# Kernel tuning notes

Measured on AMD Instinct MI355X. Metric: run time of the kernel, lower is better.

## Reference

```python
"""Hybrid decoder layer (Griffin-style gated parallel merge of three token mixers + squared-ReLU MLP).

Inputs:  x (BATCH, SEQ, D_MODEL) float32 residual stream, mem (BATCH, MEM_LEN, D_MODEL) float32 memory tokens,
         positions (BATCH, SEQ) int32 absolute token positions (used by rotary), plus per-layer parameters
         stacked along a leading DEPTH axis.
Output:  (BATCH, SEQ, D_MODEL) residual stream after DEPTH layers.

Per layer:
  h = RMSNorm(x)
  z = h @ W_in   (one combined projection; columns partitioned among: gMLP u|v, MLA q-latent | kv-latent | shared rope key,
                  memory cross-attention queries, and three per-channel branch gates)
  branch A: chunked causal gMLP spatial gating  u * (tril(W_s) v + b)  over 128-position chunks, 4 channel groups
  branch B: multi-head latent attention (low-rank q and kv, decoupled shared rotary key), QK-norm, causal
  branch C: cross-attention (4 heads) into RMSNorm(mem), QK-norm
  each branch -> its own projection to D_MODEL; merged = sum_b sigmoid(gate_b) * y_b ; x += merged @ W_out
  x += relu(RMSNorm(x) @ W1)^2 @ W2
"""
import math
import jax, jax.numpy as jnp
from jax import lax

D_MODEL = 1024
BATCH = 32
SEQ = 2048
DEPTH = 1

MEM_LEN = 256
MEM_HEADS = 4
MEM_HEAD_DIM = 128
GM_WIDTH = D_MODEL // 2
GM_CHUNK = 128
GM_GROUPS = 4
GM_GROUP_W = GM_WIDTH // GM_GROUPS
MLA_HEADS = 8
MLA_NOPE = 128
MLA_ROPE = 64
MLA_V = 128
Q_LORA = 384
KV_LORA = 256
ROPE_BASE = 10000.0
Q_BLOCK = 128
D_FF = 4 * D_MODEL
N_BRANCH = 3
EPS = 1e-6
W_GM = 2 * GM_WIDTH
W_MLA = Q_LORA + KV_LORA + MLA_ROPE
W_MEMQ = MEM_HEADS * MEM_HEAD_DIM
W_GATE = N_BRANCH * D_MODEL
W_IN_COLS = W_GM + W_MLA + W_MEMQ + W_GATE


def rmsnorm(x, g):
    xf = x.astype(jnp.float32)
    y = xf * lax.rsqrt(jnp.mean(xf * xf, axis=-1, keepdims=True) + EPS)
    return (y * g.astype(jnp.float32)).astype(x.dtype)


def layernorm(x, g, b):
    xf = x.astype(jnp.float32)
    mu = jnp.mean(xf, axis=-1, keepdims=True)
    xc = xf - mu
    y = xc * lax.rsqrt(jnp.mean(xc * xc, axis=-1, keepdims=True) + EPS)
    return (y * g.astype(jnp.float32) + b.astype(jnp.float32)).astype(x.dtype)


def rope_tables(positions):
    inv_freq = ROPE_BASE ** (-jnp.arange(0, MLA_ROPE, 2, dtype=jnp.float32) / MLA_ROPE)
    ang = positions.astype(jnp.float32)[..., None] * inv_freq
    return jnp.cos(ang), jnp.sin(ang)


def apply_rope(x, cos, sin):
    x1, x2 = jnp.split(x.astype(jnp.float32), 2, axis=-1)
    return jnp.concatenate([x1 * cos - x2 * sin, x2 * cos + x1 * sin], axis=-1).astype(x.dtype)


def gmlp_branch(z_u, z_v, g_ln, b_ln, w_s, b_s):
    B, S, _ = z_u.shape
    u = jax.nn.gelu(z_u)
    v = layernorm(jax.nn.gelu(z_v), g_ln, b_ln)
    v5 = v.reshape(B, S // GM_CHUNK, GM_CHUNK, GM_GROUPS, GM_GROUP_W)
    w_causal = jnp.tril(w_s).astype(v.dtype)
    mixed = jnp.einsum('gts,bnsgw->bntgw', w_causal, v5) + b_s.T[:, :, None].astype(v.dtype)
    return u * mixed.reshape(B, S, GM_WIDTH)


def mla_branch(c_q, c_kv, k_pe, cos, sin, g_cq, w_uq, g_ckv, w_ukv,
               g_q_nope, g_q_pe, g_k_nope, g_k_pe):
    B, S, _ = c_q.shape
    q = (rmsnorm(c_q, g_cq) @ w_uq).reshape(B, S, MLA_HEADS, MLA_NOPE + MLA_ROPE)
    q_nope, q_pe = q[..., :MLA_NOPE], q[..., MLA_NOPE:]
    kv = (rmsnorm(c_kv, g_ckv) @ w_ukv).reshape(B, S, MLA_HEADS, MLA_NOPE + MLA_V)
    k_nope, v = kv[..., :MLA_NOPE], kv[..., MLA_NOPE:]
    q_nope = rmsnorm(q_nope, g_q_nope)
    k_nope = rmsnorm(k_nope, g_k_nope)
    q_pe = apply_rope(rmsnorm(q_pe, g_q_pe), cos[:, :, None, :], sin[:, :, None, :])
    k_pe = apply_rope(rmsnorm(k_pe, g_k_pe), cos, sin)
    scale = 1.0 / math.sqrt(MLA_NOPE + MLA_ROPE)
    nb = S // Q_BLOCK
    qn_b = q_nope.reshape(B, nb, Q_BLOCK, MLA_HEADS, MLA_NOPE).transpose(1, 0, 2, 3, 4)
    qp_b = q_pe.reshape(B, nb, Q_BLOCK, MLA_HEADS, MLA_ROPE).transpose(1, 0, 2, 3, 4)
    key_pos = jnp.arange(S)

    def block(args):
        qn, qp, i = args
        s = (jnp.einsum('bqhd,bkhd->bhqk', qn, k_nope)
             + jnp.einsum('bqhd,bkd->bhqk', qp, k_pe)).astype(jnp.float32) * scale
        q_pos = i * Q_BLOCK + jnp.arange(Q_BLOCK)
        s = jnp.where((q_pos[:, None] >= key_pos[None, :])[None, None], s, -jnp.inf)
        p = jax.nn.softmax(s, axis=-1).astype(v.dtype)
        return jnp.einsum('bhqk,bkhd->bqhd', p, v)

    out = lax.map(block, (qn_b, qp_b, jnp.arange(nb)))
    return out.transpose(1, 0, 2, 3, 4).reshape(B, S, MLA_HEADS * MLA_V)


def memory_branch(q_m, mem, g_mem, w_mem_kv, g_mq, g_mk):
    B, S, _ = q_m.shape
    M = mem.shape[1]
    q = rmsnorm(q_m.reshape(B, S, MEM_HEADS, MEM_HEAD_DIM), g_mq)
    kv = (rmsnorm(mem, g_mem) @ w_mem_kv).reshape(B, M, 2, MEM_HEADS, MEM_HEAD_DIM)
    k = rmsnorm(kv[:, :, 0], g_mk)
    v = kv[:, :, 1]
    s = jnp.einsum('bshd,bmhd->bhsm', q, k).astype(jnp.float32) / math.sqrt(MEM_HEAD_DIM)
    p = jax.nn.softmax(s, axis=-1).astype(v.dtype)
    return jnp.einsum('bhsm,bmhd->bshd', p, v).reshape(B, S, MEM_HEADS * MEM_HEAD_DIM)


def setup_inputs(seed: int = 0) -> dict:
    key = jax.random.key(seed)
    ks = iter(jax.random.split(key, 40))

    def w(shape, fan_in):
        return jax.random.normal(next(ks), (DEPTH,) + shape, jnp.float32) * (fan_in ** -0.5)

    def gain(n):
        return 1.0 + 0.02 * jax.random.normal(next(ks), (DEPTH, n), jnp.float32)

    x = jax.random.normal(next(ks), (BATCH, SEQ, D_MODEL), jnp.float32)
    mem = jax.random.normal(next(ks), (BATCH, MEM_LEN, D_MODEL), jnp.float32)
    offset = jax.random.randint(next(ks), (BATCH, 1), 0, 4096, dtype=jnp.int32)
    positions = (offset + jnp.arange(SEQ, dtype=jnp.int32)[None, :]).astype(jnp.int32)
    return {
        "x": x,
        "mem": mem,
        "positions": positions,
        "g_mix": gain(D_MODEL),
        "w_in": w((D_MODEL, W_IN_COLS), D_MODEL),
        "g_cq": gain(Q_LORA),
        "w_uq": w((Q_LORA, MLA_HEADS * (MLA_NOPE + MLA_ROPE)), Q_LORA),
        "g_ckv": gain(KV_LORA),
        "w_ukv": w((KV_LORA, MLA_HEADS * (MLA_NOPE + MLA_V)), KV_LORA),
        "g_q_nope": gain(MLA_NOPE),
        "g_q_pe": gain(MLA_ROPE),
        "g_k_nope": gain(MLA_NOPE),
        "g_k_pe": gain(MLA_ROPE),
        "g_gm_ln": gain(GM_WIDTH),
        "b_gm_ln": 0.02 * jax.random.normal(next(ks), (DEPTH, GM_WIDTH), jnp.float32),
        "w_spatial": w((GM_GROUPS, GM_CHUNK, GM_CHUNK), GM_CHUNK),
        "b_spatial": 1.0 + 0.02 * jax.random.normal(next(ks), (DEPTH, GM_GROUPS, GM_CHUNK), jnp.float32),
        "g_mem": gain(D_MODEL),
        "w_mem_kv": w((D_MODEL, 2 * MEM_HEADS * MEM_HEAD_DIM), D_MODEL),
        "g_mq": gain(MEM_HEAD_DIM),
        "g_mk": gain(MEM_HEAD_DIM),
        "w_o_gm": w((GM_WIDTH, D_MODEL), GM_WIDTH),
        "w_o_mla": w((MLA_HEADS * MLA_V, D_MODEL), MLA_HEADS * MLA_V),
        "w_o_mem": w((MEM_HEADS * MEM_HEAD_DIM, D_MODEL), MEM_HEADS * MEM_HEAD_DIM),
        "w_out": w((D_MODEL, D_MODEL), D_MODEL),
        "g_ffn": gain(D_MODEL),
        "w_ff1": w((D_MODEL, D_FF), D_MODEL),
        "w_ff2": w((D_FF, D_MODEL), D_FF),
    }


def reference(x, mem, positions, g_mix, w_in, g_cq, w_uq, g_ckv, w_ukv,
              g_q_nope, g_q_pe, g_k_nope, g_k_pe, g_gm_ln, b_gm_ln, w_spatial, b_spatial,
              g_mem, w_mem_kv, g_mq, g_mk, w_o_gm, w_o_mla, w_o_mem, w_out,
              g_ffn, w_ff1, w_ff2):
    cos, sin = rope_tables(positions)
    split_at = [GM_WIDTH, W_GM, W_GM + Q_LORA, W_GM + Q_LORA + KV_LORA,
                W_GM + W_MLA, W_GM + W_MLA + W_MEMQ]
    for l in range(DEPTH):
        h = rmsnorm(x, g_mix[l])
        z = h @ w_in[l]
        z_u, z_v, c_q, c_kv, k_pe, q_m, z_g = jnp.split(z, split_at, axis=-1)
        y_gm = gmlp_branch(z_u, z_v, g_gm_ln[l], b_gm_ln[l], w_spatial[l], b_spatial[l]) @ w_o_gm[l]
        y_mla = mla_branch(c_q, c_kv, k_pe, cos, sin, g_cq[l], w_uq[l], g_ckv[l], w_ukv[l],
                           g_q_nope[l], g_q_pe[l], g_k_nope[l], g_k_pe[l]) @ w_o_mla[l]
        y_mem = memory_branch(q_m, mem, g_mem[l], w_mem_kv[l], g_mq[l], g_mk[l]) @ w_o_mem[l]
        gates = jax.nn.sigmoid(z_g).reshape(z_g.shape[:-1] + (N_BRANCH, D_MODEL))
        merged = gates[..., 0, :] * y_gm + gates[..., 1, :] * y_mla + gates[..., 2, :] * y_mem
        x = x + merged @ w_out[l]
        h2 = rmsnorm(x, g_ffn[l])
        x = x + jnp.square(jax.nn.relu(h2 @ w_ff1[l])) @ w_ff2[l]
    return x
```

## Files before the change

### kernel.hip

```cpp
#include <hip/hip_runtime.h>
#include <hip/hip_cooperative_groups.h>
#include <cstdio>
#include <cstdint>
namespace cg = cooperative_groups;
namespace pg8 {
#define PG8_LAS __attribute__((address_space(3)))
typedef unsigned short bf16_t;
typedef short bf16x8 __attribute__((ext_vector_type(8)));
typedef float f32x4 __attribute__((ext_vector_type(4)));
typedef unsigned u32x4 __attribute__((ext_vector_type(4)));
constexpr int BM = 256, BK = 64, HALF = 128, HTB = HALF * BK * 2  , STAGE_BYTES = 8 * HTB, NXCD = 8, WGM = 8;

__host__ __device__ __forceinline__ int lds_byte(int r, int c) { const int st = (r >> 4) * 2 + (c >> 5), rr = r & 15, cc = c & 31, ob = rr * 64 + cc * 2; return st * 1024 + (ob ^ (((ob >> 9) & 1) << 5)); }
__host__ __device__ __forceinline__ void stage_rc(int b, int& R, int& C) { const int st = b / 1024, sb = b % 1024, swz = sb ^ (((sb >> 9) & 1) << 5); R = (st >> 1) * 16 + swz / 64; C = (st & 1) * 32 + (swz % 64) / 2; }
__host__ __device__ __forceinline__ int perm32(int rho) { const int n = rho >> 4, i = rho & 15; return 8 * (i >> 2) + 4 * n + (i & 3); }

struct Unit { int pm, pn; };
struct Gemm { const bf16_t* A; const bf16_t* Bt; int M, N, K, lda; };

struct StaticOrder {
    int nM, nN, nwg, G, c;
    __host__ __device__ void init(int M, int N, int G_, int c_) { nM = M / BM; nN = N / BM; nwg = nM * nN; G = G_; c = c_; }
    __host__ __device__ bool next(int i, Unit& u) const {
        const long L = (long)i * G + c; if (L >= nwg) return false;
// ... 197 lines not shown
#pragma unroll
        for (int m = 0; m < 4; ++m)
#pragma unroll
            for (int bj = 0; bj < 2; ++bj) { if (bj < bj_lo) continue; float v[8]; ACC8(v, ai, bj, m, 1.0f); const float s = ssq8(v);
                if (fq == 0) P[(ai * 128 + m * 16 + rowl0) * 8 + bj * 4 + wc] = s; }
    EPI_BAR();
    float rs[8]; row_scales<NS>(rsp, rs_inv, grow0, rs);
    float g8[8];
    if (ROPE) { const int p0 = ch >> 1;
#pragma unroll
        for (int e = 0; e < 8; ++e) g8[e] = gain[(e & 1) * 32 + p0 + (e >> 1)] * oscale;
    } else { ld8f(gain + ch, g8);
#pragma unroll
        for (int e = 0; e < 8; ++e) g8[e] *= oscale; }
    f32x4 cs[4][2];
#define CS_LOAD(itn) do { const size_t gn_ = (size_t)(grow0 + ((itn) >> 2) * 128 + ((itn) & 3) * 16); cs[(itn) & 3][0] = *(const f32x4*)(rope + gn_ * 64 + ch); cs[(itn) & 3][1] = *(const f32x4*)(rope + gn_ * 64 + ch + 4); } while (0)
    if (ROPE) { CS_LOAD(0); CS_LOAD(1); CS_LOAD(2); CS_LOAD(3); }
#pragma unroll
    for (int it = 0; it < 8; ++it) { const int ai = it >> 2, m = it & 3, rl = ai * 128 + m * 16 + rowl0; const size_t grow = (size_t)(grow0 + ai * 128 + m * 16);
        __builtin_amdgcn_sched_barrier(0);
#pragma unroll
        for (int bj = 0; bj < 2; ++bj) { if (bj < bj_lo) continue;
            const f32x4 p4 = *(const LAS f32x4*)(P + rl * 8 + bj * 4);
            const float tot = ((GS == 128) ? (p4[0] + p4[1]) + (p4[2] + p4[3]) : (wc < 2 ? p4[0] + p4[1] : p4[2] + p4[3])) * rs[it] * rs[it];
            const float r = __builtin_amdgcn_rsqf(tot * (1.0f / GS) + EPSN) * rs[it];
            float v[8]; ACC8(v, ai, bj, m, r);
#pragma unroll
            for (int e = 0; e < 8; ++e) v[e] *= g8[e];
            if (ROPE) { const f32x4 c0 = cs[it & 3][0], c1 = cs[it & 3][1]; const float cv[8] = {c0[0], c0[1], c0[2], c0[3], c1[0], c1[1], c1[2], c1[3]};
#pragma unroll
                for (int k = 0; k < 4; ++k) { const float a = v[2 * k], b = v[2 * k + 1], c = cv[2 * k], sn = cv[2 * k + 1]; v[2 * k] = a * c - b * sn; v[2 * k + 1] = b * c + a * sn; } }
            st8(dst + grow * ld + bj * 128 + cl0, v); }
        __builtin_amdgcn_sched_barrier(0); if (ROPE && it + 4 < 8) CS_LOAD(it + 4); __builtin_amdgcn_sched_barrier(0); }
#undef CS_LOAD
}

enum { K_Z = 0, K_MEMKV, K_Q, K_KV, K_OUT, K_WOUT, K_FF1, K_FF2 };
template <int KIND> struct Epi {
    static constexpr bool PERM = true, AFTER_DRAIN = false;
    Bag b; int br;
    DI void operator()(const AccT& acc, const pg8::Unit& u, int wr, int wc, int fr_in, int fq_in) const {
        int ln_; asm volatile("v_mbcnt_lo_u32_b32 %0, -1, 0\n\tv_mbcnt_hi_u32_b32 %0, -1, %0" : "=v"(ln_));
        const int fr = ln_ & 15, fq = ln_ >> 4; (void)fr_in; (void)fq_in;
        const int grow0 = u.pm * 256 + wr * 64 + fr, cl0 = wc * 32 + 8 * fq, pn = u.pn, tc0 = pn * 256 + cl0;
#define IT_AI (it >> 2)
#define IT_M (it & 3)
#define IT_ROW ((size_t)(grow0 + (it >> 2) * 128 + (it & 3) * 16))
#define ITLOOP _Pragma("unroll") for (int it = 0; it < 8; ++it)
#define BJLOOP _Pragma("unroll") for (int bj = 0; bj < 2; ++bj)
#define SBE() __builtin_amdgcn_sched_barrier(0)
        if (KIND == K_Z) {
            float rs[8]; row_scales<0>(b.rstd_x, 0.f, grow0, rs);
            if (pn < 4) { bf16_t* dst = (pn < 2 ? b.zU : b.zV) + (pn & 1) * 256 + cl0;
                ITLOOP { BJLOOP { float v[8]; ACC8(v, IT_AI, bj, IT_M, rs[it]);
#pragma unroll
                    for (int e = 0; e < 8; ++e) v[e] = gelu_t(v[e]);
                    st8(dst + IT_ROW * 512 + bj * 128, v); } SBE(); }
            } else if (pn == 4 || pn == 6) { bf16_t* dst = (pn == 4 ? b.zCQ : b.zCKV) + cl0; const int ld = (pn == 4) ? 512 : 256; float* sq = (pn == 4) ? b.ssq_cq : b.ssq_ckv;
                ITLOOP { float s = 0.f; BJLOOP { float v[8]; ACC8(v, IT_AI, bj, IT_M, rs[it]); s += ssq8(v); st8(dst + IT_ROW * ld + bj * 128, v); } if (fq == 0) __hip_atomic_fetch_add(sq + IT_ROW, s, __ATOMIC_RELAXED, __HIP_MEMORY_SCOPE_AGENT); SBE(); }
            } else if (pn == 5) {
                ITLOOP { float v[8]; ACC8(v, IT_AI, 0, IT_M, rs[it]); const float s = ssq8(v); st8(b.zCQ + IT_ROW * 512 + 256 + cl0, v); if (fq == 0) __hip_atomic_fetch_add(b.ssq_cq + IT_ROW, s, __ATOMIC_RELAXED, __HIP_MEMORY_SCOPE_AGENT); SBE(); }
                headnorm<64, true, 0>(acc, b.rstd_x, 0.f, b.g_kp, 1.0f, b.zCQ + 256, 512, grow0, 1, wr, wc, fr, fq, b.P, b.rope);
            } else if (pn < 9) {
                headnorm<128, false, 0>(acc, b.rstd_x, 0.f, b.g_mq, LOG2E * 0.08838834764831845f, b.zQM + (pn - 7) * 256, 512, grow0, 0, wr, wc, fr, fq, b.P, nullptr);
            } else { bf16_t* dst = b.zG + (pn - 9) * 256 + cl0;
                ITLOOP { BJLOOP { float v[8]; ACC8(v, IT_AI, bj, IT_M, rs[it]);
#pragma unroll
                    for (int e = 0; e < 8; ++e) v[e] = sigm(v[e]);
                    st8(dst + IT_ROW * 3072 + bj * 128, v); } SBE(); }
            }
        }
        if (KIND == K_MEMKV) {
            if (pn < 2) headnorm<128, false, 0>(acc, b.rstd_mem, 0.f, b.g_mk, 1.0f, b.memkv + pn * 256, 1024, grow0, 0, wr, wc, fr, fq, b.P, nullptr);
            else { float rs[8]; row_scales<0>(b.rstd_mem, 0.f, grow0, rs); ITLOOP { BJLOOP { float v[8]; ACC8(v, IT_AI, bj, IT_M, rs[it]); st8(b.memkv + IT_ROW * 1024 + tc0 + bj * 128, v); } SBE(); } }
        }
        if (KIND == K_Q) {
            const float qs = LOG2E * 0.07216878364870323f;
            if (pn < 4) headnorm<128, false, 1>(acc, b.ssq_cq, 1.0f / 384.0f, b.g_qn, qs, b.q + pn * 256, 1536, grow0, 0, wr, wc, fr, fq, b.P, nullptr);
            else headnorm<64, true, 1>(acc, b.ssq_cq, 1.0f / 384.0f, b.g_qp, qs, b.q + pn * 256, 1536, grow0, 0, wr, wc, fr, fq, b.P, b.rope);
        }
        if (KIND == K_KV) {
            if (pn < 4) headnorm<128, false, 1>(acc, b.ssq_ckv, 1.0f / 256.0f, b.g_kn, 1.0f, b.kv + pn * 256, 2048, grow0, 0, wr, wc, fr, fq, b.P, nullptr);
            else { float rs[8]; row_scales<1>(b.ssq_ckv, 1.0f / 256.0f, grow0, rs); ITLOOP { BJLOOP { float v[8]; ACC8(v, IT_AI, bj, IT_M, rs[it]); st8(b.kv + IT_ROW * 2048 + tc0 + bj * 128, v); } SBE(); } }
        }
        if (KIND == K_OUT) {
            const int brn = br & 3; const bool accum = (br >> 8) != 0;
            u32x4 pg[4][2], pm[4][2];
#define OUT_LOAD(itn, buf) do { const size_t rw_ = (size_t)(grow0 + ((itn) >> 2) * 128 + ((itn) & 3) * 16); BJLOOP { pg[buf][bj] = *(const u32x4*)(b.zG + rw_ * 3072 + brn * 1024 + tc0 + bj * 128); \
                if (accum) pm[buf][bj] = *(const u32x4*)(b.merged + rw_ * 1024 + tc0 + bj * 128); } } while (0)
            OUT_LOAD(0, 0); OUT_LOAD(1, 1); OUT_LOAD(2, 2); OUT_LOAD(3, 3); SBE();
            ITLOOP {
                BJLOOP { const u32x4 gw = pg[it & 3][bj]; const float g[8] = {bflo(gw.x), bfhi(gw.x), bflo(gw.y), bfhi(gw.y), bflo(gw.z), bfhi(gw.z), bflo(gw.w), bfhi(gw.w)};
                    float v[8]; ACC8(v, IT_AI, bj, IT_M, 1.0f);
                    if (accum) { const u32x4 ow = pm[it & 3][bj]; const float o[8] = {bflo(ow.x), bfhi(ow.x), bflo(ow.y), bfhi(ow.y), bflo(ow.z), bfhi(ow.z), bflo(ow.w), bfhi(ow.w)};
#pragma unroll
                        for (int e = 0; e < 8; ++e) v[e] = o[e] + g[e] * v[e];
                    } else {
#pragma unroll
                        for (int e = 0; e < 8; ++e) v[e] = g[e] * v[e]; }
                    st8(b.merged + IT_ROW * 1024 + tc0 + bj * 128, v); }
                SBE(); if (it + 4 < 8) OUT_LOAD(it + 4, it & 3); SBE(); }
#undef OUT_LOAD
        }
        if (KIND == K_WOUT) {
            f32x4 px[4][2][2];
#define RES_LOAD(itn, buf) do { const float* p_ = b.x + (size_t)(grow0 + ((itn) >> 2) * 128 + ((itn) & 3) * 16) * 1024 + tc0; BJLOOP { px[buf][bj][0] = *(const f32x4*)(p_ + bj * 128); px[buf][bj][1] = *(const f32x4*)(p_ + bj * 128 + 4); } } while (0)
            RES_LOAD(0, 0); RES_LOAD(1, 1); RES_LOAD(2, 2); RES_LOAD(3, 3); SBE();
            ITLOOP {
                float s = 0.f;
                BJLOOP { float v[8]; ACC8(v, IT_AI, bj, IT_M, 1.0f); const f32x4 x0 = px[it & 3][bj][0], x1v = px[it & 3][bj][1];
                    v[0] += x0[0]; v[1] += x0[1]; v[2] += x0[2]; v[3] += x0[3]; v[4] += x1v[0]; v[5] += x1v[1]; v[6] += x1v[2]; v[7] += x1v[3];
#pragma unroll
                    for (int e = 0; e < 8; ++e) s += v[e] * v[e];
                    st8(b.x1b + IT_ROW * 1024 + tc0 + bj * 128, v); }
                s = xsum16(s); s = xsum32(s); if (fq == 0) __hip_atomic_fetch_add(b.ssq2 + IT_ROW, s, __ATOMIC_RELAXED, __HIP_MEMORY_SCOPE_AGENT);
                SBE(); if (it + 4 < 8) RES_LOAD(it + 4, it & 3); SBE(); }
#undef RES_LOAD
        }
        if (KIND == K_FF2) {
            u32x4 px[4][2];
#define RES_LOAD(itn, buf) do { const bf16_t* p_ = b.x1b + (size_t)(grow0 + ((itn) >> 2) * 128 + ((itn) & 3) * 16) * 1024 + tc0; BJLOOP { px[buf][bj] = *(const u32x4*)(p_ + bj * 128); } } while (0)
            RES_LOAD(0, 0); RES_LOAD(1, 1); RES_LOAD(2, 2); RES_LOAD(3, 3); SBE();
            ITLOOP {
                BJLOOP { float v[8]; ACC8(v, IT_AI, bj, IT_M, 1.0f); const u32x4 w = px[it & 3][bj];
                    float* op = b.out + IT_ROW * 1024 + tc0 + bj * 128;
                    *(f32x4*)op = (f32x4){v[0] + bflo(w.x), v[1] + bfhi(w.x), v[2] + bflo(w.y), v[3] + bfhi(w.y)}; *(f32x4*)(op + 4) = (f32x4){v[4] + bflo(w.z), v[5] + bfhi(w.z), v[6] + bflo(w.w), v[7] + bfhi(w.w)}; }
                SBE(); if (it + 4 < 8) RES_LOAD(it + 4, it & 3); SBE(); }
#undef RES_LOAD
        }
        if (KIND == K_FF1) {
            float rs[8]; row_scales<1>(b.ssq2, 1.0f / 1024.0f, grow0, rs);
            ITLOOP { BJLOOP { float v[8]; ACC8(v, IT_AI, bj, IT_M, rs[it]);
#pragma unroll
                for (int e = 0; e < 8; ++e) { const float t = fmaxf(v[e], 0.f); v[e] = t * t; }
                st8(b.hdn + IT_ROW * 4096 + tc0 + bj * 128, v); } SBE(); }
        }
#undef IT_AI
#undef IT_M
#undef IT_ROW
#undef ITLOOP
#undef BJLOOP
#undef SBE
    }
};

DI int crow(int r, int hi) { return (r & 3) + 8 * (r >> 2) + 4 * hi; }
DI s16x4 vtr(const LAS char* p) { return __builtin_bit_cast(s16x4, __builtin_amdgcn_ds_read_tr16_b64_v4i16((LAS v4i16_t*)p)); }
#define MFMA32(a, b, c) __builtin_amdgcn_mfma_f32_32x32x16_bf16((a), (b), (c), 0, 0, 0)
DI bf16x8 pack8(const f32x16& x, int o) { u32x4 w; w.x = cvtpk(x[o], x[o + 1]); w.y = cvtpk(x[o + 2], x[o + 3]); w.z = cvtpk(x[o + 4], x[o + 5]); w.w = cvtpk(x[o + 6], x[o + 7]); return __builtin_bit_cast(bf16x8, w); }

template <int DQK, bool CAUSAL, int ABL = 0>
DI void attn_unit(LAS char* lds, const bf16_t* Qa, int pQa, const bf16_t* Qb, int pQb, const bf16_t* Ka, int pKa, const bf16_t* Kb, int pKb,
                  const bf16_t* V, int pV, bf16_t* O, int pO, int q0, int NT) {
    constexpr int KP = DQK * 2 + 16, VP = 320, KBUF = 64 * KP, VBUF = 64 * VP, SLOT = KBUF + VBUF, NDS = DQK / 16, KB = (DQK == 192) ? 3 : 4, NKB = NDS / KB;
    constexpr float THR = 8.0f;
    constexpr int KC16 = KP / 16, NKC = KBUF / 1024, NVC = VBUF / 1024, NCH = NKC + NVC, NOPS = (NCH + 7) / 8;
    static_assert(KBUF % 1024 == 0 && VBUF % 1024 == 0 && 3 * SLOT <= P_OFF + 8192 && (NOPS == 5 || NOPS == 6), "attention ring geometry");
    int tid_ = threadIdx.x; asm volatile("" : "+v"(tid_));
    const int tid = tid_, lane = tid & 63, wid = __builtin_amdgcn_readfirstlane(tid >> 6), r = lane & 31, h = lane >> 5;
    const size_t qrow = (size_t)(q0 + 32 * wid + r);
    asm volatile("s_waitcnt lgkmcnt(0)\n\ts_barrier" ::: "memory");
    const char* gp[NOPS]; unsigned ginc[NOPS]; int loff[NOPS];
#pragma unroll
    for (int j = 0; j < NOPS; ++j) { const int c = (wid + 8 * j < NCH) ? wid + 8 * j : NCH - 1; loff[j] = c * 1024;
        if (c < NKC) { const int idx = 64 * c + lane, row = idx / KC16, cb = idx - row * KC16;
            if (DQK == 192 && cb >= 16 && cb < 24) { gp[j] = (const char*)(Kb + (size_t)row * pKb + (cb - 16) * 8); ginc[j] = 64u * (unsigned)pKb * 2u; }
            else { gp[j] = (const char*)(Ka + (size_t)row * pKa + (cb < 16 ? cb * 8 : 0)); ginc[j] = 64u * (unsigned)pKa * 2u; }
        } else { const int idx = 64 * (c - NKC) + lane, row = idx / 20, cb = idx - row * 20;
            gp[j] = (const char*)(V + (size_t)row * pV + (cb < 16 ? cb * 8 : 0)); ginc[j] = 64u * (unsigned)pV * 2u; } }
#define AT_ISSUE(slot) do { if (ABL & 8) break; _Pragma("unroll") for (int j = 0; j < NOPS; ++j) { \
        __builtin_amdgcn_global_load_lds((const unsigned*)gp[j], (LAS unsigned*)(lds + (slot) * SLOT + loff[j]), 16, 0, 0); gp[j] += ginc[j]; } } while (0)
#define AT_WAITBAR(n) asm volatile("s_waitcnt vmcnt(" #n ") lgkmcnt(0)\n\ts_barrier" ::: "memory")
#define AT_WAIT_NEWEST() do { if (NOPS == 6) AT_WAITBAR(6); else AT_WAITBAR(5); } while (0)
#define SB() __builtin_amdgcn_sched_barrier(0)
#define LDK(dst, bi) do { _Pragma("unroll") for (int j = 0; j < KB; ++j) { dst[2 * j] = *(const LAS bf16x8*)(kb_ + ((bi) * KB + j) * 32); dst[2 * j + 1] = *(const LAS bf16x8*)(kb_ + 32 * KP + ((bi) * KB + j) * 32); } } while (0)
#define MMK(src, bi) do { _Pragma("unroll") for (int j = 0; j < KB; ++j) { \
        if ((bi) == 0 && j == 0) { s0 = MFMA32(src[0], qf[0], negm); s1 = MFMA32(src[1], qf[0], negm); } \
        else { s0 = MFMA32(src[2 * j], qf[(bi) * KB + j], s0); s1 = MFMA32(src[2 * j + 1], qf[(bi) * KB + j], s1); } } } while (0)
#define TRR(dst, off) asm volatile("ds_read_b64_tr_b16 %0, %1 offset:%c2" : "=&v"(dst) : "v"(va_), "i"(off) : "memory")
#define LDV(lo, hi, s) do { _Pragma("unroll") for (int d = 0; d < 4; ++d) { TRR(lo[d], (16 * (s)) * VP + d * 64); TRR(hi[d], (16 * (s) + 8) * VP + d * 64); } } while (0)
#define MMV(lo, hi, s) do { if (ABL & 4) { _Pragma("unroll") for (int d = 0; d < 4; ++d) o[d][0] += (float)lo[d][0] + (float)hi[d][0] + (float)pf[s][d]; break; } _Pragma("unroll") for (int d = 0; d < 4; ++d) o[d] = MFMA32(((bf16x8){lo[d][0], lo[d][1], lo[d][2], lo[d][3], hi[d][0], hi[d][1], hi[d][2], hi[d][3]}), pf[s], o[d]); } while (0)
#define LGKM(n) asm volatile("s_waitcnt lgkmcnt(" #n ")" ::: "memory")
    AT_ISSUE(0);
    if (NT > 1) AT_ISSUE(1);
    bf16x8 qf[NDS];
#pragma unroll
    for (int ds = 0; ds < 8; ++ds) qf[ds] = *(const bf16x8*)(Qa + qrow * pQa + 16 * ds + 8 * h);
    if (DQK == 192) {
#pragma unroll
        for (int ds = 8; ds < NDS; ++ds) qf[ds] = *(const bf16x8*)(Qb + qrow * pQb + 16 * (ds - 8) + 8 * h); }
    AT_WAITBAR(0);
    float mhat = 0.f, lsum = 0.f;
    f32x16 negm;
#pragma unroll
    for (int i = 0; i < 16; ++i) negm[i] = 0.f;
    f32x16 o[4];
#pragma unroll
    for (int d = 0; d < 4; ++d)
#pragma unroll
        for (int i = 0; i < 16; ++i) o[d][i] = 0.f;
    const int qmin = q0 + 32 * wid, qpos = qmin + r;
    const int q4 = (lane & 15) >> 2, p4 = lane & 3, blk = (lane >> 4) & 1;
    int sc = 0, sn2 = 2;
#pragma unroll 1
    for (int t = 0; t < NT; ++t) {
        if (t + 2 < NT) AT_ISSUE(sn2);
        const bool active = !CAUSAL || (64 * t <= qmin + 31);
        if (active) {
            const LAS char* kb_ = lds + sc * SLOT + r * KP + 16 * h; const LAS char* vb_ = lds + sc * SLOT + KBUF + (4 * h + q4) * VP + blk * 32 + p4 * 8;
            f32x16 s0, s1;
            bf16x8 fa[2 * KB], fb[2 * KB];
            SB(); LDK(fa, 0); SB();
#pragma unroll
            for (int bi = 0; bi < NKB; ++bi) {
                if (bi & 1) { if (bi + 1 < NKB) LDK(fa, bi + 1); SB(); MMK(fb, bi); SB(); }
                else { if (bi + 1 < NKB) LDK(fb, bi + 1); SB(); MMK(fa, bi); SB(); } }
            if (CAUSAL && (64 * t + 63 > qmin)) {
#pragma unroll
                for (int i = 0; i < 16; ++i) { const int kv = 64 * t + crow(i, h); if (kv > qpos) s0[i] = -INFINITY; if (kv + 32 > qpos) s1[i] = -INFINITY; } }
            float a_ = fmaxf(fmaxf(s0[0], s0[1]), s1[0]), b_ = fmaxf(fmaxf(s0[2], s0[3]), s1[1]); a_ = fmaxf(fmaxf(a_, s1[2]), s1[3]);
#pragma unroll
            for (int i = 4; i < 16; i += 4) { a_ = fmaxf(fmaxf(a_, s0[i]), s0[i + 1]); b_ = fmaxf(fmaxf(b_, s0[i + 2]), s0[i + 3]); a_ = fmaxf(fmaxf(a_, s1[i]), s1[i + 1]); b_ = fmaxf(fmaxf(b_, s1[i + 2]), s1[i + 3]); }
            const float rm = xmax32(fmaxf(a_, b_));
            const unsigned va_ = (unsigned)(size_t)vb_;
            s16x4 la[4], ha[4], lb[4], hb[4];
            SB(); LDV(la, ha, 0); SB();
            if (t == 0 || __any(rm > THR)) {
                const float dl = (t == 0) ? rm : fmaxf(rm, 0.f), fsc = __builtin_amdgcn_exp2f(-dl);
                mhat += dl; lsum *= fsc;
#pragma unroll
                for (int i = 0; i < 16; ++i) { s0[i] -= dl; s1[i] -= dl; negm[i] = -mhat; }
                if (t != 0) {
#pragma unroll
                    for (int d = 0; d < 4; ++d)
#pragma unroll
                        for (int i = 0; i < 16; ++i) o[d][i] *= fsc; } }
            float ps = 0.f;
#pragma unroll
            for (int i = 0; i < 16; ++i) { s0[i] = __builtin_amdgcn_exp2f(s0[i]); s1[i] = __builtin_amdgcn_exp2f(s1[i]); ps += s0[i] + s1[i]; }
            lsum += ps;
            bf16x8 pf[4]; pf[0] = pack8(s0, 0); pf[1] = pack8(s0, 8); pf[2] = pack8(s1, 0); pf[3] = pack8(s1, 8);
            SB(); LDV(lb, hb, 1); LGKM(8); SB(); MMV(la, ha, 0); SB();
            LDV(la, ha, 2); LGKM(8); SB(); MMV(lb, hb, 1); SB();
            LDV(lb, hb, 3); LGKM(8); SB(); MMV(la, ha, 2); SB();
            LGKM(0); SB(); MMV(lb, hb, 3); SB();
        }
        if (t + 1 < NT) { if (t + 2 < NT) AT_WAIT_NEWEST(); else AT_WAITBAR(0); }
        sn2 = sc; sc = (sc == 2) ? 0 : sc + 1;
    }
    lsum = xsum32(lsum);
    const float inv = 1.0f / lsum;
    bf16_t* orow = O + qrow * pO + 8 * h;
#pragma unroll
    for (int d = 0; d < 4; ++d)
#pragma unroll
        for (int gp = 0; gp < 2; ++gp) { const int g = 2 * gp;
            const unsigned ax = cvtpk(o[d][4 * g] * inv, o[d][4 * g + 1] * inv), ay = cvtpk(o[d][4 * g + 2] * inv, o[d][4 * g + 3] * inv);
            const unsigned bx = cvtpk(o[d][4 * g + 4] * inv, o[d][4 * g + 5] * inv), by = cvtpk(o[d][4 * g + 6] * inv, o[d][4 * g + 7] * inv);
            const auto rx = __builtin_amdgcn_permlane32_swap(ax, bx, false, false); const auto ry = __builtin_amdgcn_permlane32_swap(ay, by, false, false);
            *(u32x4*)(orow + 32 * d + 16 * gp) = (u32x4){rx[0], ry[0], rx[1], ry[1]}; }
#undef AT_ISSUE
#undef AT_WAITBAR
#undef AT_WAIT_NEWEST
#undef SB
#undef LDK
#undef MMK
#undef LDV
#undef MMV
#undef TRR
#undef LGKM
}

DI void gmlp_unit(LAS char* lds, bf16_t* zU, const bf16_t* zV, const float* g_ln, const float* b_ln, const bf16_t* Wb, const float* b_sp, int R0, bool dummy = false) {
    constexpr int WP = 272, VP = 320;
    int tid_ = threadIdx.x; asm volatile("" : "+v"(tid_));
    const int tid = tid_, lane = tid & 63, wid = __builtin_amdgcn_readfirstlane(tid >> 6), r = lane & 31, h = lane >> 5;
    LAS char* Wl = lds; LAS char* Vn = lds + 128 * WP; LAS float* St = (LAS float*)(lds + 128 * WP + 128 * VP);
    __syncthreads();
    { u32x4 rw[16];
#pragma unroll
      for (int i = 0; i < 16; ++i) rw[i] = *(const u32x4*)(zV + (size_t)(R0 + wid * 16 + i) * 512 + lane * 8);
#pragma unroll
      for (int i = 0; i < 16; ++i) { const int s = wid * 16 + i; const u32x4 w = rw[i];
        const float v[8] = {bflo(w.x), bfhi(w.x), bflo(w.y), bfhi(w.y), bflo(w.z), bfhi(w.z), bflo(w.w), bfhi(w.w)};
        float a = 0.f, q = 0.f;
#pragma unroll
        for (int e = 0; e < 8; ++e) { a += v[e]; q += v[e] * v[e]; }
        a = wave_sum(a); q = wave_sum(q);
        const float mu = a * (1.0f / 512.0f), var = fmaxf(q * (1.0f / 512.0f) - mu * mu, 0.f);
        if (lane == 0) { St[2 * s] = mu; St[2 * s + 1] = __builtin_amdgcn_rsqf(var + EPSN); } } }
    const int q4 = (lane & 15) >> 2, p4 = lane & 3, blk = (lane >> 4) & 1, cb = wid & 3, tp = wid >> 2;
    const int lt = tid >> 4, lc8 = (tid & 15) * 8;
    u32x4 pw[4], pv[4]; f32x4 pg[2], pb[2];
#define GM_FETCH(g) do { _Pragma("unroll") for (int i = 0; i < 4; ++i) { pw[i] = *(const u32x4*)(Wb + (size_t)(g) * 16384 + (lt + 32 * i) * 128 + lc8); pv[i] = *(const u32x4*)(zV + (size_t)(R0 + lt + 32 * i) * 512 + (g) * 128 + lc8); } \
        pg[0] = *(const f32x4*)(g_ln + (g) * 128 + lc8); pg[1] = *(const f32x4*)(g_ln + (g) * 128 + lc8 + 4); pb[0] = *(const f32x4*)(b_ln + (g) * 128 + lc8); pb[1] = *(const f32x4*)(b_ln + (g) * 128 + lc8 + 4); } while (0)
    GM_FETCH(0);
#pragma unroll 1
    for (int g = 0; g < 4; ++g) {
        __syncthreads();
#pragma unroll
        for (int i = 0; i < 4; ++i) { const int s = lt + 32 * i;
            *(LAS u32x4*)(Wl + s * WP + lc8 * 2) = pw[i];
            const u32x4 w = pv[i]; float v[8] = {bflo(w.x), bfhi(w.x), bflo(w.y), bfhi(w.y), bflo(w.z), bfhi(w.z), bflo(w.w), bfhi(w.w)};
            const float mu = St[2 * s], rsd = St[2 * s + 1];
#pragma unroll
            for (int e = 0; e < 8; ++e) v[e] = (v[e] - mu) * rsd * pg[e >> 2][e & 3] + pb[e >> 2][e & 3];
            u32x4 o; o.x = cvtpk(v[0], v[1]); o.y = cvtpk(v[2], v[3]); o.z = cvtpk(v[4], v[5]); o.w = cvtpk(v[6], v[7]); *(LAS u32x4*)(Vn + s * VP + lc8 * 2) = o; }
        __syncthreads();
        if (g + 1 < 4) GM_FETCH(g + 1);
        u32x2 uw[2][4]; float bs[2];
#pragma unroll
        for (int tb = 0; tb < 2; ++tb) { const int t = 32 * (2 * tp + tb) + r; bs[tb] = b_sp[g * 128 + t]; const bf16_t* up = zU + (size_t)(R0 + t) * 512 + g * 128 + 32 * cb + 4 * h;
#pragma unroll
            for (int k = 0; k < 4; ++k) uw[tb][k] = *(const u32x2*)(up + 8 * k); }
        f32x16 a0, a1;
#pragma unroll
        for (int i = 0; i < 16; ++i) { a0[i] = 0.f; a1[i] = 0.f; }
        const int tb0 = 2 * tp, tb1 = 2 * tp + 1;
        const LAS char* vb_ = Vn + (8 * h + q4) * VP + cb * 64 + blk * 32 + p4 * 8;
        bf16x8 af[8], b0f[8], b1f[8];
#pragma unroll
        for (int ss = 0; ss < 8; ++ss) {
            if (16 * ss <= 32 * tb1 + 31) {
                const s16x4 lo = vtr(vb_ + (16 * ss) * VP), hi = vtr(vb_ + (16 * ss + 4) * VP);
                af[ss] = (bf16x8){lo[0], lo[1], lo[2], lo[3], hi[0], hi[1], hi[2], hi[3]};
                b1f[ss] = *(const LAS bf16x8*)(Wl + (32 * tb1 + r) * WP + (16 * ss + 8 * h) * 2);
                if (16 * ss <= 32 * tb0 + 31) b0f[ss] = *(const LAS bf16x8*)(Wl + (32 * tb0 + r) * WP + (16 * ss + 8 * h) * 2); } }
        __builtin_amdgcn_sched_barrier(0);
#pragma unroll
        for (int ss = 0; ss < 8; ++ss) {
            if (16 * ss <= 32 * tb1 + 31) { a1 = MFMA32(af[ss], b1f[ss], a1); if (16 * ss <= 32 * tb0 + 31) a0 = MFMA32(af[ss], b0f[ss], a0); } }
#pragma unroll
        for (int tb = 0; tb < 2; ++tb) { const int t = 32 * (2 * tp + tb) + r; bf16_t* up = zU + (size_t)(R0 + t) * 512 + g * 128 + 32 * cb + 4 * h;
#pragma unroll
            for (int k = 0; k < 4; ++k) { const u32x2 u2 = uw[tb][k]; u32x2 w; const f32x16& a = tb ? a1 : a0; const float b_ = bs[tb];
                w.x = cvtpk(bflo(u2.x) * (a[4 * k] + b_), bfhi(u2.x) * (a[4 * k + 1] + b_)); w.y = cvtpk(bflo(u2.y) * (a[4 * k + 2] + b_), bfhi(u2.y) * (a[4 * k + 3] + b_));
                if (dummy) w = u2;
                *(u32x2*)(up + 8 * k) = w; } }
    }
#undef GM_FETCH
}

DI int srccol(int mat, int n) {
    if (mat == 0) { if (n < 1408) return n; if (n < 1472) { const int c = n - 1408; return 1664 + (c & 1) * 32 + (c >> 1); } if (n < 1536) return -1; if (n < 1792) return 1408 + (n - 1536); return n - 64; }
    if (mat == 1) { if (n < 1024) return (n >> 7) * 192 + (n & 127); const int c = n - 1024, hh = c >> 6, cc = c & 63; return hh * 192 + 128 + (cc & 1) * 32 + (cc >> 1); }
    if (mat == 2) { if (n < 1024) return (n >> 7) * 256 + (n & 127); const int c = n - 1024; return (c >> 7) * 256 + 128 + (c & 127); }
    return n;
}
DI void transpose_item(const float* W, const float* gain, int K, int Ns, int Nd, int mat, bf16_t* WT, LAS float* scr, int item, int lane) {
    const int nblk = Nd / 32, kb = item / nblk, nb = item % nblk, k0 = 64 * kb, n0 = 32 * nb;
    const int sc = srccol(mat, n0 + (lane & 31));
#pragma unroll 8
    for (int i = 0; i < 32; ++i) { const int kk = 2 * i + (lane >> 5); float v = 0.f; if (sc >= 0) v = W[(size_t)(k0 + kk) * Ns + sc]; if (gain) v *= gain[k0 + kk]; scr[kk * 33 + (lane & 31)] = v; }
    asm volatile("s_waitcnt lgkmcnt(0)" ::: "memory");
    const int c = lane & 7;
#pragma unroll
    for (int j = 0; j < 4; ++j) { const int n = (lane >> 3) + 8 * j; const LAS float* s = scr + (8 * c) * 33 + n;
        u32x4 o; o.x = cvtpk(s[0 * 33], s[1 * 33]); o.y = cvtpk(s[2 * 33], s[3 * 33]); o.z = cvtpk(s[4 * 33], s[5 * 33]); o.w = cvtpk(s[6 * 33], s[7 * 33]);
        *(u32x4*)(WT + (size_t)(n0 + n) * K + k0 + 8 * c) = o; }
    asm volatile("s_waitcnt lgkmcnt(0)" ::: "memory");
}
template <int NR> DI void rows_to_bf16(const float* x0, bf16_t* o0, float* rstd0, int rstride, int nvalid, int lane) {
    f32x4 v[NR][4];
#pragma unroll
    for (int r = 0; r < NR; ++r) { const f32x4* xr = (const f32x4*)(x0 + (size_t)(r < nvalid ? r : 0) * rstride * 1024) + lane;
#pragma unroll
        for (int j = 0; j < 4; ++j) v[r][j] = xr[64 * j]; }
#pragma unroll
    for (int r = 0; r < NR; ++r) { if (r >= nvalid) break; float s = 0.f;
#pragma unroll
        for (int j = 0; j < 4; ++j) s += (v[r][j][0] * v[r][j][0] + v[r][j][1] * v[r][j][1]) + (v[r][j][2] * v[r][j][2] + v[r][j][3] * v[r][j][3]);
        s = wave_sum(s);
        u32x2* o8 = (u32x2*)(o0 + (size_t)r * rstride * 1024) + lane;
#pragma unroll
        for (int j = 0; j < 4; ++j) { u32x2 w; w.x = cvtpk(v[r][j][0], v[r][j][1]); w.y = cvtpk(v[r][j][2], v[r][j][3]); o8[64 * j] = w; }
        if (lane == 0) rstd0[(size_t)r * rstride] = __builtin_amdgcn_rsqf(s * (1.0f / 1024.0f) + EPSN); }
}


#define RLX_AGENT __ATOMIC_RELAXED, __HIP_MEMORY_SCOPE_AGENT
#define XB_TMO      128
#define XB_XCNT(j)  (256  + 64 * (j))
#define XB_XSUB(j)  (1280 + 64 * (j))
#define XB_XGEN(j)  (2304 + 64 * (j))
#define XB_TOP      3328
#define XB_TOPGEN   3392
#define XCD_BAR_WORDS 3456
#define XB_SPIN_CAP (1u << 18)

__device__ __forceinline__ unsigned xb_ld(unsigned* p)              { return __hip_atomic_load(p, __ATOMIC_RELAXED, __HIP_MEMORY_SCOPE_AGENT); }
__device__ __forceinline__ unsigned xb_add(unsigned* p, unsigned v) { return __hip_atomic_fetch_add(p, v, __ATOMIC_RELAXED, __HIP_MEMORY_SCOPE_AGENT); }
__device__ __forceinline__ unsigned xb_xcc_id() { return (unsigned)__builtin_amdgcn_s_getreg((3 << 11) | 20) & 0xFu; }
#define XB_SPIN(cond, bar) do { unsigned _sp = 0; while (cond) { __builtin_amdgcn_s_sleep(1); \
    if ((++_sp & 255u) == 0u) { if (xb_ld(&(bar)[XB_TMO])) break; if (_sp > XB_SPIN_CAP) { atomicAdd(&(bar)[XB_TMO], 1u); break; } } } } while (0)

struct XcdBarrier {
    unsigned* bar; unsigned x;
    volatile LAS unsigned* st;
};

__device__ __forceinline__ XcdBarrier xcd_barrier_post(unsigned* bar, volatile LAS unsigned* st) {
    XcdBarrier b; b.bar = bar; b.x = xb_xcc_id(); b.st = st;
    if (threadIdx.x == 0) (void)xb_add(&bar[XB_XCNT(b.x)], 1u);
    return b;
}
__device__ __forceinline__ void xcd_barrier_complete(unsigned* bar, unsigned x, unsigned& nloc, unsigned& nx) {
    const unsigned G = gridDim.x * gridDim.y * gridDim.z;
    unsigned sum, cnt, mine, sp = 0u;
    for (;;) {
        sum = 0u; cnt = 0u; mine = 0u;
#pragma unroll
        for (unsigned j = 0; j < 16; ++j) { const unsigned c = xb_ld(&bar[XB_XCNT(j)]); sum += c; cnt += (c > 0u) ? 1u : 0u; mine = (j == x) ? c : mine; }
        if (sum == G) break;
        __builtin_amdgcn_s_sleep(1);
        if ((++sp & 255u) == 0u) { if (xb_ld(&bar[XB_TMO])) break; if (sp > XB_SPIN_CAP) { atomicAdd(&bar[XB_TMO], 1u); break; } }
    }
    nloc = mine > 0u ? mine : 1u; nx = cnt > 0u ? cnt : 1u;
}

// ... 236 lines not shown
```

Baseline: 3.170 ms.

## Split attention QK tile into halves and overlap first-half softmax/PV with second

Restructures the attention inner loop to compute the two 32-key score halves sequentially. Exponentiation, packing and P·V for the first half start before the second half's QK MFMAs finish, with a deferred max-correction that rescales the accumulator and partial sum. It also replaces the per-op load increment array with a bitmask plus two shared increments, and drops the double V-fragment buffer, to cut register pressure. The trade is more serialized LGKM waits and an extra output rescale, including on the first tile.

```diff
diff --git a/kernel.hip b/kernel.hip
--- a/kernel.hip
+++ b/kernel.hip
@@ -373,7 +373,7 @@
 template <int DQK, bool CAUSAL, int ABL = 0>
 DI void attn_unit(LAS char* lds, const bf16_t* Qa, int pQa, const bf16_t* Qb, int pQb, const bf16_t* Ka, int pKa, const bf16_t* Kb, int pKb,
                   const bf16_t* V, int pV, bf16_t* O, int pO, int q0, int NT) {
-    constexpr int KP = DQK * 2 + 16, VP = 320, KBUF = 64 * KP, VBUF = 64 * VP, SLOT = KBUF + VBUF, NDS = DQK / 16, KB = (DQK == 192) ? 3 : 4, NKB = NDS / KB;
+    constexpr int KP = DQK * 2 + 16, VP = 320, KBUF = 64 * KP, VBUF = 64 * VP, SLOT = KBUF + VBUF, NDS = DQK / 16, HB = (DQK == 192) ? 2 : 4, NBH = NDS / HB;
     constexpr float THR = 8.0f;
     constexpr int KC16 = KP / 16, NKC = KBUF / 1024, NVC = VBUF / 1024, NCH = NKC + NVC, NOPS = (NCH + 7) / 8;
     static_assert(KBUF % 1024 == 0 && VBUF % 1024 == 0 && 3 * SLOT <= P_OFF + 8192 && (NOPS == 5 || NOPS == 6), "attention ring geometry");
@@ -381,23 +381,22 @@
     const int tid = tid_, lane = tid & 63, wid = __builtin_amdgcn_readfirstlane(tid >> 6), r = lane & 31, h = lane >> 5;
     const size_t qrow = (size_t)(q0 + 32 * wid + r);
     asm volatile("s_waitcnt lgkmcnt(0)\n\ts_barrier" ::: "memory");
-    const char* gp[NOPS]; unsigned ginc[NOPS]; int loff[NOPS];
+    const char* gp[NOPS]; int loff[NOPS]; unsigned peflags = 0u;
 #pragma unroll
     for (int j = 0; j < NOPS; ++j) { const int c = (wid + 8 * j < NCH) ? wid + 8 * j : NCH - 1; loff[j] = c * 1024;
         if (c < NKC) { const int idx = 64 * c + lane, row = idx / KC16, cb = idx - row * KC16;
-            if (DQK == 192 && cb >= 16 && cb < 24) { gp[j] = (const char*)(Kb + (size_t)row * pKb + (cb - 16) * 8); ginc[j] = 64u * (unsigned)pKb * 2u; }
-            else { gp[j] = (const char*)(Ka + (size_t)row * pKa + (cb < 16 ? cb * 8 : 0)); ginc[j] = 64u * (unsigned)pKa * 2u; }
+            if (DQK == 192 && cb >= 16 && cb < 24) { gp[j] = (const char*)(Kb + (size_t)row * pKb + (cb - 16) * 8); peflags |= 1u << j; }
+            else { gp[j] = (const char*)(Ka + (size_t)row * pKa + (cb < 16 ? cb * 8 : 0)); }
         } else { const int idx = 64 * (c - NKC) + lane, row = idx / 20, cb = idx - row * 20;
-            gp[j] = (const char*)(V + (size_t)row * pV + (cb < 16 ? cb * 8 : 0)); ginc[j] = 64u * (unsigned)pV * 2u; } }
+            gp[j] = (const char*)(V + (size_t)row * pV + (cb < 16 ? cb * 8 : 0)); } }
+    const unsigned incA = 64u * (unsigned)pKa * 2u, incB = 64u * (unsigned)pKb * 2u;
 #define AT_ISSUE(slot) do { if (ABL & 8) break; _Pragma("unroll") for (int j = 0; j < NOPS; ++j) { \
-        __builtin_amdgcn_global_load_lds((const unsigned*)gp[j], (LAS unsigned*)(lds + (slot) * SLOT + loff[j]), 16, 0, 0); gp[j] += ginc[j]; } } while (0)
+        __builtin_amdgcn_global_load_lds((const unsigned*)gp[j], (LAS unsigned*)(lds + (slot) * SLOT + loff[j]), 16, 0, 0); gp[j] += ((peflags >> j) & 1u) ? incB : incA; } } while (0)
 #define AT_WAITBAR(n) asm volatile("s_waitcnt vmcnt(" #n ") lgkmcnt(0)\n\ts_barrier" ::: "memory")
 #define AT_WAIT_NEWEST() do { if (NOPS == 6) AT_WAITBAR(6); else AT_WAITBAR(5); } while (0)
 #define SB() __builtin_amdgcn_sched_barrier(0)
-#define LDK(dst, bi) do { _Pragma("unroll") for (int j = 0; j < KB; ++j) { dst[2 * j] = *(const LAS bf16x8*)(kb_ + ((bi) * KB + j) * 32); dst[2 * j + 1] = *(const LAS bf16x8*)(kb_ + 32 * KP + ((bi) * KB + j) * 32); } } while (0)
-#define MMK(src, bi) do { _Pragma("unroll") for (int j = 0; j < KB; ++j) { \
-        if ((bi) == 0 && j == 0) { s0 = MFMA32(src[0], qf[0], negm); s1 = MFMA32(src[1], qf[0], negm); } \
-        else { s0 = MFMA32(src[2 * j], qf[(bi) * KB + j], s0); s1 = MFMA32(src[2 * j + 1], qf[(bi) * KB + j], s1); } } } while (0)
+#define LDH(dst, half, b2) do { _Pragma("unroll") for (int j = 0; j < HB; ++j) dst[j] = *(const LAS bf16x8*)(kb_ + (half) * 32 * KP + ((b2) * HB + j) * 32); } while (0)
+#define MMH(S, src, b2) do { _Pragma("unroll") for (int j = 0; j < HB; ++j) { if ((b2) == 0 && j == 0) S = MFMA32(src[0], qf[0], negm); else S = MFMA32(src[j], qf[(b2) * HB + j], S); } } while (0)
 #define TRR(dst, off) asm volatile("ds_read_b64_tr_b16 %0, %1 offset:%c2" : "=&v"(dst) : "v"(va_), "i"(off) : "memory")
 #define LDV(lo, hi, s) do { _Pragma("unroll") for (int d = 0; d < 4; ++d) { TRR(lo[d], (16 * (s)) * VP + d * 64); TRR(hi[d], (16 * (s) + 8) * VP + d * 64); } } while (0)
 #define MMV(lo, hi, s) do { if (ABL & 4) { _Pragma("unroll") for (int d = 0; d < 4; ++d) o[d][0] += (float)lo[d][0] + (float)hi[d][0] + (float)pf[s][d]; break; } _Pragma("unroll") for (int d = 0; d < 4; ++d) o[d] = MFMA32(((bf16x8){lo[d][0], lo[d][1], lo[d][2], lo[d][3], hi[d][0], hi[d][1], hi[d][2], hi[d][3]}), pf[s], o[d]); } while (0)
@@ -430,41 +429,54 @@
         if (active) {
             const LAS char* kb_ = lds + sc * SLOT + r * KP + 16 * h; const LAS char* vb_ = lds + sc * SLOT + KBUF + (4 * h + q4) * VP + blk * 32 + p4 * 8;
             f32x16 s0, s1;
-            bf16x8 fa[2 * KB], fb[2 * KB];
-            SB(); LDK(fa, 0); SB();
-#pragma unroll
-            for (int bi = 0; bi < NKB; ++bi) {
-                if (bi & 1) { if (bi + 1 < NKB) LDK(fa, bi + 1); SB(); MMK(fb, bi); SB(); }
-                else { if (bi + 1 < NKB) LDK(fb, bi + 1); SB(); MMK(fa, bi); SB(); } }
+            bf16x8 fa[HB], fb[HB];
+            const unsigned va_ = (unsigned)(size_t)vb_;
+            s16x4 la[4], ha[4];
+            float m0 = 0.f, ps = 0.f; bf16x8 pf[4];
+            SB(); LDH(fa, 0, 0); SB();
+#pragma unroll
+            for (int bb = 0; bb < 2 * NBH; ++bb) {
+                const int nb = bb + 1;
+                if (nb < 2 * NBH) { if (nb & 1) LDH(fb, nb / NBH, nb % NBH); else LDH(fa, nb / NBH, nb % NBH); }
+                SB();
+                if (bb < NBH) { if (bb & 1) MMH(s0, fb, bb % NBH); else MMH(s0, fa, bb % NBH); }
+                else          { if (bb & 1) MMH(s1, fb, bb % NBH); else MMH(s1, fa, bb % NBH); }
+                if (bb == NBH) {
+                    if (CAUSAL && (64 * t + 31 > qmin)) {
+#pragma unroll
+                        for (int i = 0; i < 16; ++i) { const int kv = 64 * t + crow(i, h); if (kv > qpos) s0[i] = -INFINITY; } }
+                    float m0b = fmaxf(fmaxf(s0[3], s0[4]), s0[5]); m0 = fmaxf(fmaxf(s0[0], s0[1]), s0[2]);
+#pragma unroll
+                    for (int i = 6; i < 15; i += 3) { m0 = fmaxf(fmaxf(m0, s0[i]), s0[i + 1]); m0b = fmaxf(m0b, s0[i + 2]); }
+                    m0 = fmaxf(fmaxf(m0, m0b), s0[15]);
+#pragma unroll
+                    for (int i = 0; i < 16; ++i) { s0[i] = __builtin_amdgcn_exp2f(s0[i]); ps += s0[i]; }
+                    pf[0] = pack8(s0, 0); pf[1] = pack8(s0, 8); }
+                SB(); }
+            LDV(la, ha, 0); SB(); LGKM(0); SB();
+            MMV(la, ha, 0); SB(); LDV(la, ha, 1); LGKM(0); SB(); MMV(la, ha, 1); SB(); LDV(la, ha, 2); SB();
             if (CAUSAL && (64 * t + 63 > qmin)) {
 #pragma unroll
-                for (int i = 0; i < 16; ++i) { const int kv = 64 * t + crow(i, h); if (kv > qpos) s0[i] = -INFINITY; if (kv + 32 > qpos) s1[i] = -INFINITY; } }
-            float a_ = fmaxf(fmaxf(s0[0], s0[1]), s1[0]), b_ = fmaxf(fmaxf(s0[2], s0[3]), s1[1]); a_ = fmaxf(fmaxf(a_, s1[2]), s1[3]);
-#pragma unroll
-            for (int i = 4; i < 16; i += 4) { a_ = fmaxf(fmaxf(a_, s0[i]), s0[i + 1]); b_ = fmaxf(fmaxf(b_, s0[i + 2]), s0[i + 3]); a_ = fmaxf(fmaxf(a_, s1[i]), s1[i + 1]); b_ = fmaxf(fmaxf(b_, s1[i + 2]), s1[i + 3]); }
-            const float rm = xmax32(fmaxf(a_, b_));
-            const unsigned va_ = (unsigned)(size_t)vb_;
-            s16x4 la[4], ha[4], lb[4], hb[4];
-            SB(); LDV(la, ha, 0); SB();
+                for (int i = 0; i < 16; ++i) { const int kv = 64 * t + 32 + crow(i, h); if (kv > qpos) s1[i] = -INFINITY; } }
+            float m1 = fmaxf(fmaxf(s1[0], s1[1]), s1[2]), m1b = fmaxf(fmaxf(s1[3], s1[4]), s1[5]);
+#pragma unroll
+            for (int i = 6; i < 15; i += 3) { m1 = fmaxf(fmaxf(m1, s1[i]), s1[i + 1]); m1b = fmaxf(m1b, s1[i + 2]); }
+            m1 = fmaxf(fmaxf(m1, m1b), s1[15]);
+            const float rm = xmax32(fmaxf(m0, m1));
             if (t == 0 || __any(rm > THR)) {
                 const float dl = (t == 0) ? rm : fmaxf(rm, 0.f), fsc = __builtin_amdgcn_exp2f(-dl);
-                mhat += dl; lsum *= fsc;
-#pragma unroll
-                for (int i = 0; i < 16; ++i) { s0[i] -= dl; s1[i] -= dl; negm[i] = -mhat; }
-                if (t != 0) {
-#pragma unroll
-                    for (int d = 0; d < 4; ++d)
-#pragma unroll
-                        for (int i = 0; i < 16; ++i) o[d][i] *= fsc; } }
-            float ps = 0.f;
-#pragma unroll
-            for (int i = 0; i < 16; ++i) { s0[i] = __builtin_amdgcn_exp2f(s0[i]); s1[i] = __builtin_amdgcn_exp2f(s1[i]); ps += s0[i] + s1[i]; }
+                mhat += dl; lsum *= fsc; ps *= fsc;
+#pragma unroll
+                for (int i = 0; i < 16; ++i) { s1[i] -= dl; negm[i] = -mhat; }
+#pragma unroll
+                for (int d = 0; d < 4; ++d)
+#pragma unroll
+                    for (int i = 0; i < 16; ++i) o[d][i] *= fsc; }
+#pragma unroll
+            for (int i = 0; i < 16; ++i) { s1[i] = __builtin_amdgcn_exp2f(s1[i]); ps += s1[i]; }
             lsum += ps;
-            bf16x8 pf[4]; pf[0] = pack8(s0, 0); pf[1] = pack8(s0, 8); pf[2] = pack8(s1, 0); pf[3] = pack8(s1, 8);
-            SB(); LDV(lb, hb, 1); LGKM(8); SB(); MMV(la, ha, 0); SB();
-            LDV(la, ha, 2); LGKM(8); SB(); MMV(lb, hb, 1); SB();
-            LDV(lb, hb, 3); LGKM(8); SB(); MMV(la, ha, 2); SB();
-            LGKM(0); SB(); MMV(lb, hb, 3); SB();
+            pf[2] = pack8(s1, 0); pf[3] = pack8(s1, 8);
+            SB(); LGKM(0); SB(); MMV(la, ha, 2); SB(); LDV(la, ha, 3); LGKM(0); SB(); MMV(la, ha, 3); SB();
         }
         if (t + 1 < NT) { if (t + 2 < NT) AT_WAIT_NEWEST(); else AT_WAITBAR(0); }
         sn2 = sc; sc = (sc == 2) ? 0 : sc + 1;
@@ -484,8 +496,8 @@
 #undef AT_WAITBAR
 #undef AT_WAIT_NEWEST
 #undef SB
-#undef LDK
-#undef MMK
+#undef LDH
+#undef MMH
 #undef LDV
 #undef MMV
 #undef TRR
```

Result: no change. 3.141 ms, median of 2 (-0.9%).
